# Kernel tuning notes

Measured on AMD Instinct MI355X. Metric: run time of the kernel, lower is better.

Reference implementation:

```python
import math
import jax
import jax.numpy as jnp
from jax import lax

D_MODEL = 2048
BATCH = 1
SEQ = 8192
DEPTH = 4

N_A_LAYERS = DEPTH // 2
N_B_LAYERS = DEPTH - N_A_LAYERS
RW_HEAD = 64
RW_HEADS = D_MODEL // RW_HEAD
LORA_DECAY = 96
LORA_A = 128
LORA_V = 64
LORA_G = 256
N_SHIFT_MIX = 6
GN_EPS = 64e-5
NSA_HEADS = 16
NSA_GROUPS = 4
NSA_REP = NSA_HEADS // NSA_GROUPS
NSA_HD = D_MODEL // NSA_HEADS
N_KV_PARTS = 6
CMP_STRIDE = 16
CMP_LEN = 2 * CMP_STRIDE
SEL_BLOCK = 64
SEL_TOP = 16
WINDOW = 512
QBLK = 128
N_BRANCH = 3
SEL_FORCE = 1e4
NEG_INF = -1e30
REL_BUCKETS = 32
REL_MAX_DIST = 128
D_FF = 4 * D_MODEL
NORM_EPS = 1e-6


def rmsnorm(x, g):
    xf = x.astype(jnp.float32)
    y = xf * lax.rsqrt(jnp.mean(xf * xf, axis=-1, keepdims=True) + NORM_EPS)
    return (y * g.astype(jnp.float32)).astype(x.dtype)


def t5_bucket(dist):
    n = jnp.maximum(dist, 0)
    max_exact = REL_BUCKETS // 2
    nf = jnp.maximum(n, 1).astype(jnp.float32)
    large = max_exact + (jnp.log(nf / max_exact) / math.log(REL_MAX_DIST / max_exact)
                         * (REL_BUCKETS - max_exact)).astype(jnp.int32)
    large = jnp.minimum(large, REL_BUCKETS - 1)
    return jnp.where(n < max_exact, n, large)


def sqrelu_mlp(xn, w_up, w_down):
    return jnp.square(jax.nn.relu(xn @ w_up)) @ w_down


def _rwkv7_step(S, inp):
    r, w, k, v, a, b = inp
    sa = jnp.einsum('bhij,bhj->bhi', S, a)
    S = S * w[:, :, None, :] + sa[..., None] * b[:, :, None, :] + v[..., None] * k[:, :, None, :]
    return S, jnp.einsum('bhij,bhj->bhi', S, r)


def rwkv7_time_mix(xn, mu, wr, wk, wv, wo, w0, w1, w2, a0, a1, a2, g1, g2,
                   k_k, k_a, r_k, lnx_w, lnx_b, v_first, v0, v1, v2):
    B, T, C = xn.shape
    H, N = RW_HEADS, RW_HEAD
    f32 = jnp.float32
    xx = jnp.pad(xn[:, :-1], ((0, 0), (1, 0), (0, 0))) - xn
    xr, xw, xk, xv, xa, xg = [xn + xx * mu[i] for i in range(N_SHIFT_MIX)]
    r = xr @ wr
    w = -jax.nn.softplus(-(w0 + jnp.tanh(xw @ w1) @ w2)) - 0.5
    k = xk @ wk
    v = xv @ wv
    if v_first is None:
        v_first = v
    else:
        v = v + (v_first - v) * jax.nn.sigmoid(v0 + (xv @ v1) @ v2)
    a = jax.nn.sigmoid(a0 + (xa @ a1) @ a2)
    g = jax.nn.sigmoid(xg @ g1) @ g2
    kk = (k * k_k).astype(f32).reshape(B, T, H, N)
    kk = kk * lax.rsqrt(jnp.maximum(jnp.sum(kk * kk, -1, keepdims=True), 1e-24))
    k = k * (1.0 + (a - 1.0) * k_a)

    def heads(u):
        return u.astype(f32).reshape(B, T, H, N)

    rf, kf, vf, af = heads(r), heads(k), heads(v), heads(a)
    decay = jnp.exp(-jnp.exp(heads(w)))
    xs = tuple(jnp.moveaxis(u, 1, 0) for u in (rf, decay, kf, vf, -kk, kk * af))
    S0 = jnp.zeros((B, H, N, N), f32)
    _, y = lax.scan(_rwkv7_step, S0, xs)
    y = jnp.moveaxis(y, 0, 1)
    mean = jnp.mean(y, -1, keepdims=True)
    var = jnp.mean(jnp.square(y - mean), -1, keepdims=True)
    y = ((y - mean) * lax.rsqrt(var + GN_EPS)).reshape(B, T, C) * lnx_w + lnx_b
    bonus = (jnp.sum(rf * kf * r_k, -1, keepdims=True) * vf).reshape(B, T, C)
    out = ((y + bonus) * g).astype(xn.dtype) @ wo
    return out, v_first


def compress_blocks(u, pe, w1, b1, w2):
    B, T, G, D = u.shape
    u16 = u.reshape(B, T // CMP_STRIDE, CMP_STRIDE, G, D)
    blocks = jnp.concatenate([u16[:, :-1], u16[:, 1:]], axis=2) + pe[None, None, :, None, :]
    flat = blocks.transpose(0, 1, 3, 2, 4).reshape(B, T // CMP_STRIDE - 1, G, CMP_LEN * D)
    return jax.nn.gelu(flat @ w1 + b1) @ w2


def nsa_shared_kv(h, kv_norm_g, w_kv, cmp_pe, cmp_w1, cmp_b1, cmp_w2):
    B, T, _ = h.shape
    G, D = NSA_GROUPS, NSA_HD
    kv = (rmsnorm(h, kv_norm_g) @ w_kv).reshape(B, T, N_KV_PARTS, G, D)
    kc = compress_blocks(kv[:, :, 0], cmp_pe[0], cmp_w1[0], cmp_b1[0], cmp_w2[0])
    vc = compress_blocks(kv[:, :, 1], cmp_pe[1], cmp_w1[1], cmp_b1[1], cmp_w2[1])
    n_s = T // SEL_BLOCK
    ks = kv[:, :, 2].reshape(B, n_s, SEL_BLOCK, G, D).transpose(0, 3, 1, 2, 4)
    vs = kv[:, :, 3].reshape(B, n_s, SEL_BLOCK, G, D).transpose(0, 3, 1, 2, 4)
    pad = ((0, 0), (WINDOW, 0), (0, 0), (0, 0))
    kw = jnp.pad(kv[:, :, 4], pad)
    vw = jnp.pad(kv[:, :, 5], pad)
    return kc, vc, ks, vs, kw, vw


def nsa_attention(hn, wq, wo, rel_bias, kc, vc, ks, vs, kw, vw):
    B, T, _ = hn.shape
    G, R, D = NSA_GROUPS, NSA_REP, NSA_HD
    f32 = jnp.float32
    n_c = kc.shape[1]
    n_s = ks.shape[2]
    top = min(SEL_TOP, n_s)
    n_qb = T // QBLK
    proj = hn @ wq
    q = (proj[..., :NSA_HEADS * D] * (D ** -0.5)).reshape(B, n_qb, QBLK, G, R, D).transpose(1, 0, 2, 3, 4, 5)
    gates = jax.nn.sigmoid(proj[..., NSA_HEADS * D:].astype(f32)).reshape(
        B, n_qb, QBLK, G, R, N_BRANCH).transpose(1, 0, 2, 3, 4, 5)
    table = rel_bias.astype(f32)
    table_g = table.reshape(REL_BUCKETS, G, R).transpose(1, 0, 2)
    cmp_end = jnp.arange(n_c) * CMP_STRIDE + (CMP_LEN - 1)
    blk_start = jnp.arange(n_s) * SEL_BLOCK
    overlap = (((cmp_end[:, None] - (CMP_LEN - 1)) <= (blk_start[None, :] + SEL_BLOCK - 1))
               & (cmp_end[:, None] >= blk_start[None, :])).astype(f32)
    b_idx = jnp.arange(B)[:, None, None, None]
    g_idx = jnp.arange(G)[None, :, None, None]
    sel_off = jnp.arange(SEL_BLOCK)

    def head_bias(dist):
        bias = table[t5_bucket(dist)]
        return bias.reshape(dist.shape + (G, R)).transpose(2, 3, 0, 1)

    def block(args):
        qb, gb, qi = args
        t = qi * QBLK + jnp.arange(QBLK)
        m_c = cmp_end[None, :] <= t[:, None]
        s_c = jnp.einsum('bqgrd,bcgd->bgrqc', qb, kc).astype(f32) + head_bias(t[:, None] - cmp_end[None, :])
        p_c = jnp.where(m_c, jax.nn.softmax(jnp.where(m_c, s_c, NEG_INF), axis=-1), 0.0)
        o_c = jnp.einsum('bgrqc,bcgd->bqgrd', p_c, vc)
        imp = jnp.einsum('bgrqc,cs->bgqs', p_c, overlap)
        blk_ok = blk_start[None, :] <= t[:, None]
        forced = (blk_start[None, :] == (t[:, None] // SEL_BLOCK) * SEL_BLOCK) | (blk_start[None, :] == 0)
        score = jnp.where(forced, SEL_FORCE, jnp.where(blk_ok, imp, -SEL_FORCE))
        _, idx = lax.top_k(score, top)
        k_sel = ks[b_idx, g_idx, idx]
        v_sel = vs[b_idx, g_idx, idx]
        dist_s = t[None, None, :, None, None] - (idx[..., None] * SEL_BLOCK + sel_off)
        m_s = dist_s >= 0
        bias_s = jnp.moveaxis(table_g[g_idx[..., None], t5_bucket(dist_s)], -1, 2)
        s_s = jnp.einsum('bqgrd,bgqkld->bgrqkl', qb, k_sel).astype(f32) + bias_s
        s_s = jnp.where(m_s[:, :, None], s_s, NEG_INF).reshape(B, G, R, QBLK, top * SEL_BLOCK)
        p_s = jax.nn.softmax(s_s, axis=-1).reshape(B, G, R, QBLK, top, SEL_BLOCK)
        o_s = jnp.einsum('bgrqkl,bgqkld->bqgrd', p_s, v_sel)
        kwb = lax.dynamic_slice_in_dim(kw, qi * QBLK, WINDOW + QBLK, axis=1)
        vwb = lax.dynamic_slice_in_dim(vw, qi * QBLK, WINDOW + QBLK, axis=1)
        kpos = qi * QBLK - WINDOW + jnp.arange(WINDOW + QBLK)
        dist_w = t[:, None] - kpos[None, :]
        m_w = (dist_w >= 0) & (dist_w < WINDOW) & (kpos[None, :] >= 0)
        s_w = jnp.einsum('bqgrd,bkgd->bgrqk', qb, kwb).astype(f32) + head_bias(dist_w)
        p_w = jax.nn.softmax(jnp.where(m_w, s_w, NEG_INF), axis=-1)
        o_w = jnp.einsum('bgrqk,bkgd->bqgrd', p_w, vwb)
        o = gb[..., 0:1] * o_c + gb[..., 1:2] * o_s + gb[..., 2:3] * o_w
        return o.astype(hn.dtype)

    out = lax.map(block, (q, gates, jnp.arange(n_qb)))
    out = out.transpose(1, 0, 2, 3, 4, 5).reshape(B, T, NSA_HEADS * D)
    return out @ wo


def setup_inputs(seed: int = 0) -> dict:
    key = jax.random.key(seed)
    keys = iter(jax.random.split(key, 48))
    f32 = jnp.float32

    def nrm(shape, scale):
        return jax.random.normal(next(keys), shape, f32) * scale

    def gain(shape):
        return 1.0 + 0.02 * jax.random.normal(next(keys), shape, f32)

    def unif(shape, lo, hi):
        return jax.random.uniform(next(keys), shape, f32, lo, hi)

    nA, nB, D = N_A_LAYERS, N_B_LAYERS, D_MODEL
    H, N = RW_HEADS, RW_HEAD
    HB, G, HD = NSA_HEADS, NSA_GROUPS, NSA_HD
    sD = D ** -0.5
    return {
        'x': nrm((BATCH, SEQ, D), 1.0),
        'a_norm_g': gain((nA, D)),
        'rw_mu': unif((nA, N_SHIFT_MIX, D), 0.0, 1.0),
        'rw_wr': nrm((nA, D, D), sD),
        'rw_wk': nrm((nA, D, D), sD),
        'rw_wv': nrm((nA, D, D), sD),
        'rw_wo': nrm((nA, D, D), 0.5 * sD),
        'rw_w0': unif((nA, D), -6.0, -1.0),
        'rw_w1': nrm((nA, D, LORA_DECAY), sD),
        'rw_w2': nrm((nA, LORA_DECAY, D), 0.1 * LORA_DECAY ** -0.5),
        'rw_a0': nrm((nA, D), 0.1),
        'rw_a1': nrm((nA, D, LORA_A), sD),
        'rw_a2': nrm((nA, LORA_A, D), 0.1 * LORA_A ** -0.5),
        'rw_v0': nrm((nA - 1, D), 0.1),
        'rw_v1': nrm((nA - 1, D, LORA_V), sD),
        'rw_v2': nrm((nA - 1, LORA_V, D), 0.1 * LORA_V ** -0.5),
        'rw_g1': nrm((nA, D, LORA_G), sD),
        'rw_g2': nrm((nA, LORA_G, D), LORA_G ** -0.5),
        'rw_kk': 0.85 + nrm((nA, D), 0.02),
        'rw_ka': gain((nA, D)),
        'rw_rk': nrm((nA, H, N), 0.1),
        'rw_lnx_w': gain((nA, D)),
        'rw_lnx_b': nrm((nA, D), 0.02),
        'kv_norm_g': gain((D,)),
        'w_kv': nrm((D, N_KV_PARTS * G * HD), sD),
        'cmp_pe': nrm((2, CMP_LEN, HD), 0.1),
        'cmp_w1': nrm((2, CMP_LEN * HD, HD), (CMP_LEN * HD) ** -0.5),
        'cmp_b1': nrm((2, HD), 0.02),
        'cmp_w2': nrm((2, HD, HD), HD ** -0.5),
        'b_norm_g': gain((nB, D)),
        'nsa_wq': nrm((nB, D, HB * HD + N_BRANCH * HB), sD),
        'nsa_wo': nrm((nB, HB * HD, D), 0.5 * (HB * HD) ** -0.5),
        'rel_bias': nrm((REL_BUCKETS, HB), 0.5),
        'm_norm_g': gain((DEPTH, D)),
        'mlp_up': nrm((DEPTH, D, D_FF), sD),
        'mlp_down': nrm((DEPTH, D_FF, D), 0.5 * D_FF ** -0.5),
        'final_norm_g': gain((D,)),
    }


def reference(x, a_norm_g, rw_mu, rw_wr, rw_wk, rw_wv, rw_wo, rw_w0, rw_w1, rw_w2,
              rw_a0, rw_a1, rw_a2, rw_v0, rw_v1, rw_v2, rw_g1, rw_g2, rw_kk, rw_ka, rw_rk,
              rw_lnx_w, rw_lnx_b, kv_norm_g, w_kv, cmp_pe, cmp_w1, cmp_b1, cmp_w2,
              b_norm_g, nsa_wq, nsa_wo, rel_bias, m_norm_g, mlp_up, mlp_down, final_norm_g):
    h = x
    v_first = None
    for layer in range(DEPTH):
        if layer < N_A_LAYERS:
            i = layer
# ... rest of the reference not shown
```

## Files before the change

### kernel.hip

```cpp
#include <hip/hip_runtime.h>
#include <hip/hip_cooperative_groups.h>
#include <cstdio>
namespace cg = cooperative_groups;

#define LAS __attribute__((address_space(3)))
#define GAS __attribute__((address_space(1)))
typedef unsigned short bf16_t;
typedef short bf16x8 __attribute__((ext_vector_type(8)));
typedef short bf16x4 __attribute__((ext_vector_type(4)));
typedef float f32x4 __attribute__((ext_vector_type(4)));
typedef float f32x2v __attribute__((ext_vector_type(2)));
typedef unsigned u32x2 __attribute__((ext_vector_type(2)));
typedef unsigned u32x4 __attribute__((ext_vector_type(4)));

constexpr int T = 8192, D = 2048, DFF = 8192;
constexpr size_t MiB = 1ull << 20;
constexpr size_t OFF_RW = 0, RW_STRIDE = 40 * MiB;
constexpr size_t RW_WR = 0, RW_WK = 8 * MiB, RW_WV = 16 * MiB, RW_WO = 24 * MiB, RW_W1 = 32 * MiB, RW_A1 = 33 * MiB, RW_V1 = 34 * MiB, RW_G1 = 35 * MiB,
                 RW_W2 = 36 * MiB, RW_A2 = 37 * MiB, RW_V2 = 38 * MiB, RW_G2 = 39 * MiB;
constexpr size_t OFF_WKV = 80 * MiB, OFF_CW1 = 92 * MiB, OFF_CW2 = 96 * MiB, OFF_WQ = 97 * MiB, WQ_STRIDE = 9 * MiB, OFF_NWO = 115 * MiB,
                 OFF_C1 = 131 * MiB, OFF_C1P = 131 * MiB + 65536, OFF_MLPW = 132 * MiB, OFF_H = 196 * MiB, OFF_S = 260 * MiB;
constexpr size_t OFF_X6 = OFF_S, OFF_R = OFF_S + 192 * MiB, OFF_W = OFF_R + 64 * MiB, OFF_K = OFF_W + 64 * MiB, OFF_V = OFF_K + 64 * MiB, OFF_VF = OFF_V + 64 * MiB,
                 OFF_NA = OFF_VF + 64 * MiB, OFF_AA = OFF_NA + 64 * MiB, OFF_TW = OFF_AA + 64 * MiB, OFF_TA = OFF_TW + 4 * MiB, OFF_TV = OFF_TA + 4 * MiB, OFF_TG = OFF_TV + 4 * MiB,
                 OFF_BON = OFF_TG + 4 * MiB, OFF_RW_END = OFF_BON + 1 * MiB;
constexpr size_t OFF_U = OFF_R, OFF_Y = OFF_X6 + 64 * MiB, OFF_G = OFF_X6 + 128 * MiB, OFF_Z = OFF_X6 + 32 * MiB, OFF_XN = OFF_X6;
constexpr size_t OFF_KVN = OFF_S, OFF_HN = OFF_S + 32 * MiB, OFF_KV = OFF_S + 64 * MiB, OFF_VTS = OFF_S + 112 * MiB, OFF_VTW = OFF_S + 120 * MiB, OFF_Q = OFF_S + 128 * MiB,
                 OFF_GATES = OFF_S + 160 * MiB, OFF_ACMP = OFF_S + 162 * MiB, OFF_HID = OFF_S + 194 * MiB, OFF_KC = OFF_S + 196 * MiB, OFF_VCT = OFF_S + 197 * MiB,
                 OFF_O = OFF_S + 198 * MiB, OFF_XN2 = OFF_S + 230 * MiB, OFF_U2 = OFF_S + 262 * MiB;
constexpr size_t OFF_MLPW2 = OFF_RW_END, WS_NEED = OFF_MLPW2 + 64 * MiB;
constexpr int LDS_BYTES = 138 * 1024, LDS_DESC = 0, LDS_JOBS = 5120, LDS_CONV = 7936, LDS_WORK = 9216;

struct Params { const float* in[37]; float* out; unsigned char* ws; };

__device__ __forceinline__ int ltid() { int t = threadIdx.x; asm volatile("" : "+v"(t)); return t; }
__device__ __forceinline__ unsigned cvt_pk_bf16(float lo, float hi) { unsigned r; asm volatile("v_cvt_pk_bf16_f32 %0, %1, %2" : "=v"(r) : "v"(lo), "v"(hi)); return r; }
__device__ __forceinline__ void store_bf4(bf16_t* p, f32x4 v) { u32x2 w; w.x = cvt_pk_bf16(v[0], v[1]); w.y = cvt_pk_bf16(v[2], v[3]); *(GAS u32x2*)p = w; }
__device__ __forceinline__ float wave_sum(float v) {
#pragma unroll
    for (int o = 32; o; o >>= 1) v += __shfl_xor(v, o);
    return v;
}
template <int CTRL> __device__ __forceinline__ float dpp_f(float x) { return __int_as_float(__builtin_amdgcn_update_dpp(0, __float_as_int(x), CTRL, 0xF, 0xF, true)); }
__device__ __forceinline__ float red16(float x) { x += dpp_f<0xB1>(x); x += dpp_f<0x4E>(x); x += dpp_f<0x141>(x); x += dpp_f<0x140>(x); return x; }
__device__ __forceinline__ float xmax4(float x) {
    auto a = __builtin_amdgcn_permlane16_swap(__float_as_uint(x), __float_as_uint(x), false, false);
    x = fmaxf(__uint_as_float(a[0]), __uint_as_float(a[1]));
    auto b = __builtin_amdgcn_permlane32_swap(__float_as_uint(x), __float_as_uint(x), false, false);
    return fmaxf(__uint_as_float(b[0]), __uint_as_float(b[1]));
}
__device__ __forceinline__ float xsum4(float x) {
    auto a = __builtin_amdgcn_permlane16_swap(__float_as_uint(x), __float_as_uint(x), false, false);
// ... 153 lines not shown
                const int kl = q + 4 * i;
                tl[(l15 * 4 + 0) * 34 + kl] = (unsigned short)(p01 & 0xffffu); tl[(l15 * 4 + 1) * 34 + kl] = (unsigned short)(p01 >> 16);
                tl[(l15 * 4 + 2) * 34 + kl] = (unsigned short)(p23 & 0xffffu); tl[(l15 * 4 + 3) * 34 + kl] = (unsigned short)(p23 >> 16);
            }
            wave_fence();
            const LAS unsigned* rp = (const LAS unsigned*)(tl + lane * 34);
#pragma unroll
            for (int j = 0; j < 4; ++j) { u32x4 w; w.x = rp[4 * j + 0]; w.y = rp[4 * j + 1]; w.z = rp[4 * j + 2]; w.w = rp[4 * j + 3]; *(GAS u32x4*)(dst + (size_t)(n0 + lane) * Kp + k0 + 8 * j) = w; }
            wave_fence();
        }
#undef CW_LOAD
    }
}

__device__ __forceinline__ void phase_scan(const float* __restrict__ R, const float* __restrict__ W, const float* __restrict__ Kb, const float* __restrict__ V,
                           const float* __restrict__ NA, const float* __restrict__ NB, float* __restrict__ Y, LAS unsigned char* lds, const LAS Conv* cv, int nconv) {
    const int wid = ltid() >> 6, lane = ltid() & 63, nb = gridDim.x;
    constexpr int CH = 16, BUF_F = CH * 320 + 64;
    if ((wid & 3) >= 2) {
        const int widx = (wid >> 2) * 2 + (wid & 1);
        conv_worker(cv, nconv, (int)blockIdx.x * 4 + widx, nb * 4, (LAS unsigned short*)(lds + 2 * (2 * BUF_F + 64) * 4) + widx * (64 * 34 + 32), lane);
        return;
    }
    if (wid >= 2) return;
    LAS float* wbase = (LAS float*)lds + wid * (2 * BUF_F + 64);
    LAS float* ybuf = wbase + 2 * BUF_F;
    const int rl = lane >> 4, cl = lane & 15;
    for (int u = (int)blockIdx.x + nb * wid; u < 512; u += nb * 2) {
        int head, rowgrp;
        if (nb == 256) { const int xcd = blockIdx.x & 7, slot = (blockIdx.x >> 3) + 32 * wid; head = xcd * 4 + (slot >> 4); rowgrp = slot & 15; }
        else { head = u >> 4; rowgrp = u & 15; }
        const int cbase = head * 64, rowbase = rowgrp * 4;
        const GAS float* arr[5] = {(const GAS float*)W, (const GAS float*)Kb, (const GAS float*)NA, (const GAS float*)NB, (const GAS float*)R};
        const GAS float* Vg = (const GAS float*)V; GAS float* Yg = (GAS float*)Y;
        f32x4 pre[20]; float prev;
#define SCAN_LOAD(t0) do { _Pragma("unroll") for (int a = 0; a < 5; ++a) _Pragma("unroll") for (int i = 0; i < 4; ++i) \
            pre[a * 4 + i] = *(const GAS f32x4*)(arr[a] + (size_t)((t0) + 4 * i + rl) * D + cbase + cl * 4); \
            prev = Vg[(size_t)((t0) + (lane >> 2)) * D + cbase + rowbase + (lane & 3)]; } while (0)
#define SCAN_STORE(buf) do { _Pragma("unroll") for (int a = 0; a < 5; ++a) _Pragma("unroll") for (int i = 0; i < 4; ++i) \
            *(LAS f32x4*)((buf) + ((4 * i + rl) * 5 + a) * 64 + cl * 4) = pre[a * 4 + i]; (buf)[CH * 320 + lane] = prev; } while (0)
        SCAN_LOAD(0);
        SCAN_STORE(wbase);
        wave_fence();
        f32x4 S = {0.f, 0.f, 0.f, 0.f};
        for (int c = 0; c < T / CH; ++c) {
            LAS float* cur = wbase + (c & 1) * BUF_F;
            LAS float* nxt = wbase + ((c + 1) & 1) * BUF_F;
            const bool more = (c + 1) < T / CH;
            if (more) SCAN_LOAD((c + 1) * CH);
            float yacc = 0.f;
            f32x4 w4, k4, a4, b4, r4; float v;
#define SCAN_RD(s_) do { const LAS float* sp = cur + (s_) * 320 + cl * 4; w4 = *(const LAS f32x4*)(sp); k4 = *(const LAS f32x4*)(sp + 64); a4 = *(const LAS f32x4*)(sp + 128); \
                b4 = *(const LAS f32x4*)(sp + 192); r4 = *(const LAS f32x4*)(sp + 256); v = cur[CH * 320 + (s_) * 4 + rl]; } while (0)
            SCAN_RD(0);
            f32x4 pr = r4;
#pragma unroll
            for (int s = 0; s < CH; ++s) {
                const f32x4 cw = w4, ck = k4, ca = a4, cb = b4, cr = r4; const float cv = v;
                if (s + 1 < CH) SCAN_RD(s + 1);
                __builtin_amdgcn_sched_barrier(0);
                f32x2v ta = (f32x2v){S[0], S[1]} * (f32x2v){ca[0], ca[1]}; ta = (f32x2v){S[2], S[3]} * (f32x2v){ca[2], ca[3]} + ta;
                f32x2v ty = (f32x2v){S[0], S[1]} * (f32x2v){pr[0], pr[1]}; ty = (f32x2v){S[2], S[3]} * (f32x2v){pr[2], pr[3]} + ty;
                float sa = ta[0] + ta[1];
                float y = ty[0] + ty[1];
                const f32x4 cc = S * cw + cv * ck;
                sa += dpp_f<0xB1>(sa); y += dpp_f<0xB1>(y);
                sa += dpp_f<0x4E>(sa); y += dpp_f<0x4E>(y);
                sa += dpp_f<0x141>(sa); y += dpp_f<0x141>(y);
                sa += dpp_f<0x140>(sa); y += dpp_f<0x140>(y);
                S = sa * cb + cc;
                if (s > 0) yacc = (cl == s - 1) ? y : yacc;
                pr = cr;
            }
            {
                float y = S[0] * pr[0] + S[1] * pr[1] + S[2] * pr[2] + S[3] * pr[3];
                y = red16(y);
                yacc = (cl == CH - 1) ? y : yacc;
            }
#undef SCAN_RD
            Yg[(size_t)(c * CH + cl) * D + cbase + rowbase + rl] = yacc;
            if (more) SCAN_STORE(nxt);
            wave_fence();
        }
#undef SCAN_LOAD
#undef SCAN_STORE
    }
}

enum { EP_F32 = 0, EP_BF16, EP_TANH, EP_SIGM, EP_RELU2, EP_RESID, EP_DECAY, EP_SIGB, EP_VMIX, EP_Q, EP_GELU };
struct Job { const bf16_t* A; const bf16_t* Bt; void* out; const float* aux; const float* aux2; int nM, nN, ldc, mode, ustart, pad0; };
struct Unit { int pm, pn, job; };
constexpr int BM = 256, BK = 64, HALF = 128, HTB = HALF * BK * 2;
__device__ __forceinline__ int lds_byte(int r, int c) { const int st = (r >> 4) * 2 + (c >> 5), rr = r & 15, cc = c & 31, ob = rr * 64 + cc * 2; return st * 1024 + (ob ^ (((ob >> 9) & 1) << 5)); }
__device__ __forceinline__ void stage_rc(int b, int& R, int& C) { const int st = b / 1024, sb = b % 1024, swz = sb ^ (((sb >> 9) & 1) << 5); R = (st >> 1) * 16 + swz / 64; C = (st & 1) * 32 + (swz % 64) / 2; }

__device__ __forceinline__ bool next_unit(const LAS Job* jobs, int nj, int total, int i, Unit& u) {
    const long L = (long)i * gridDim.x + blockIdx.x;
    if (L >= total) return false;
    int j = 0;
    for (int q = 1; q < nj; ++q) if ((int)L >= jobs[q].ustart) j = q;
// ... 344 lines not shown
    LAS float* lut = (LAS float*)lds;
    LAS float* impw = lut + 4 * 132;
    LAS float* comb = impw + 8 * 16 * 132;
    LAS unsigned* selm = (LAS unsigned*)(comb + 8 * 128);
    LAS int* clist = (LAS int*)(selm + 64 * 4);
    LAS unsigned char* kl = (LAS unsigned char*)(clist + 128);
    LAS unsigned char* vl = kl + KTILE_B;
    LAS unsigned char* kl1 = (LAS unsigned char*)impw;
    LAS unsigned char* vl1 = kl1 + KTILE_B;
    for (int idx = blockIdx.x; idx < 512; idx += gridDim.x) {
        const int tid = ltid(), wid = tid >> 6, lane = tid & 63, r = wid & 3, sub = wid >> 2, tok = lane & 15, q = lane >> 4;
        LAS float* myimp = impw + wid * 16 * 132;
        const LAS float* mylut = lut + r * 132;
        const int g = idx & 3, jj = idx >> 2, tt = (jj < 64) ? 127 - jj : jj - 64, h = g * 4 + r;
        __syncthreads();
        for (int e = tid; e < 4 * 129; e += 512) { const int rr = e / 129, n = e % 129; lut[rr * 132 + n] = ((const GAS float*)relb)[t5_bucket_dev(n) * 16 + g * 4 + rr]; }
        for (int half = 0; half < 2; ++half) {
            const int tt32 = tt * 2 + half;
            int t1[1]; t1[0] = tt32 * 32 + sub * 16 + tok;
            const int t = t1[0];
            __syncthreads();
            for (int e = lane; e < 16 * 132; e += 64) myimp[e] = 0.f;
            const int nch = ((2 * tt32) >> 6) + 1;
            if (tid < 128) clist[tid] = tid;
            __syncthreads();
            bf16x8 qf[1][4];
#pragma unroll
            for (int kk = 0; kk < 4; ++kk) qf[0][kk] = *(const GAS bf16x8*)(Q + (size_t)t * 2048 + h * 128 + kk * 32 + q * 8);
            f32x4 O[1][8]; float m[1], l[1];
            m[0] = -1e30f; l[0] = 0.f;
            run_branch<0, 1>(clist, nch, KC + (size_t)(g * 512) * 256, 256, VCT + g * 512, 2048, qf, m, l, O, t1, mylut, nullptr, 0.f, myimp, kl, vl, kl1, vl1, tid, lane);
            const float inv_l = l[0] > 0.f ? 1.f / l[0] : 0.f;
            l[0] = 0.f;
#pragma unroll
            for (int dt = 0; dt < 8; ++dt) O[0][dt] = (f32x4){0.f, 0.f, 0.f, 0.f};
            run_branch<1, 1>(clist, nch, KC + (size_t)(g * 512) * 256, 256, VCT + g * 512, 2048, qf, m, l, O, t1, mylut, nullptr, inv_l, myimp, kl, vl, kl1, vl1, tid, lane);
            { const float g0 = ((const GAS float*)GATES)[(size_t)t * 48 + g * 12 + r * 3 + 0];
#pragma unroll
              for (int dt = 0; dt < 8; ++dt) store_bf4(Oo + (size_t)t * 2048 + h * 128 + dt * 16 + q * 4, O[0][dt] * (inv_l * g0)); }
            __syncthreads();
            {
                LAS float* cb = comb + wid * 128;
                for (int i = 0; i < 4; ++i) {
                    const int tk = wid * 4 + i, sb = tk >> 4, row = tk & 15, tq = tt32 * 32 + tk, cur = tq >> 6;
                    float v0 = 0.f, v1 = 0.f;
#pragma unroll
                    for (int rr = 0; rr < 4; ++rr) { const LAS float* ip = impw + ((sb * 4 + rr) * 16 + row) * 132; v0 += ip[lane]; v1 += ip[lane + 64]; }
                    cb[lane] = v0; cb[lane + 64] = v1;
                    wave_fence();
                    bool sel0, sel1;
                    if (cur + 1 <= 16) { sel0 = lane <= cur; sel1 = false; }
                    else {
// ... 20 lines not shown
            unsigned u0 = 0, u1 = 0, u2 = 0, u3 = 0;
            for (int k = 0; k < 64; ++k) { u0 |= selm[k * 4 + 0]; u1 |= selm[k * 4 + 1]; u2 |= selm[k * 4 + 2]; u3 |= selm[k * 4 + 3]; }
            int n = 0;
            for (int s = 0; s <= smax; ++s) { const unsigned w = s < 32 ? u0 : (s < 64 ? u1 : (s < 96 ? u2 : u3)); if ((w >> (s & 31)) & 1u) clist[n++] = s; }
            clist[127] = n;
        }
        __syncthreads();
        const int nsel = clist[127];
        {
            const int th = sub;
            int t2[2]; t2[0] = tt * 64 + th * 32 + tok; t2[1] = t2[0] + 16;
            bf16x8 qf[2][4];
#pragma unroll
            for (int nt = 0; nt < 2; ++nt)
#pragma unroll
                for (int kk = 0; kk < 4; ++kk) qf[nt][kk] = *(const GAS bf16x8*)(Q + (size_t)t2[nt] * 2048 + h * 128 + kk * 32 + q * 8);
            f32x4 O[2][8]; float m[2], l[2];
            m[0] = -1e30f; m[1] = -1e30f; l[0] = 0.f; l[1] = 0.f;
#pragma unroll
            for (int nt = 0; nt < 2; ++nt)
#pragma unroll
                for (int dt = 0; dt < 8; ++dt) O[nt][dt] = (f32x4){0.f, 0.f, 0.f, 0.f};
            run_branch<2, 2>(clist, nsel, KV + 1024 + g * 128, 3072, VTS + (size_t)(g * 128) * 8192, 8192, qf, m, l, O, t2, mylut, selm + (th * 32 + tok) * 4, 0.f, myimp, kl, vl, kl1, vl1, tid, lane);
#pragma unroll
            for (int nt = 0; nt < 2; ++nt) {
                const float sc = l[nt] > 0.f ? ((const GAS float*)GATES)[(size_t)t2[nt] * 48 + g * 12 + r * 3 + 1] / l[nt] : 0.f;
#pragma unroll
                for (int dt = 0; dt < 8; ++dt) {
                    bf16_t* op = Oo + (size_t)t2[nt] * 2048 + h * 128 + dt * 16 + q * 4;
                    const u32x2 w = *(const GAS u32x2*)op;
                    f32x4 v = O[nt][dt] * sc;
                    v[0] += __uint_as_float(w.x << 16); v[1] += __uint_as_float(w.x & 0xffff0000u); v[2] += __uint_as_float(w.y << 16); v[3] += __uint_as_float(w.y & 0xffff0000u);
                    store_bf4(op, v);
                }
                __builtin_amdgcn_sched_barrier(0);
            }
            const int lo = (tt * 64 - 511 > 0 ? tt * 64 - 511 : 0) >> 6, hi = smax;
            if (tid <= hi - lo) clist[tid] = lo + tid;
            __syncthreads();
            m[0] = -1e30f; m[1] = -1e30f; l[0] = 0.f; l[1] = 0.f;
#pragma unroll
            for (int nt = 0; nt < 2; ++nt)
#pragma unroll
                for (int dt = 0; dt < 8; ++dt) O[nt][dt] = (f32x4){0.f, 0.f, 0.f, 0.f};
            run_branch<3, 2>(clist, hi - lo + 1, KV + 2048 + g * 128, 3072, VTW + (size_t)(g * 128) * 8192, 8192, qf, m, l, O, t2, mylut, nullptr, 0.f, myimp, kl, vl, kl1, vl1, tid, lane);
#pragma unroll
            for (int nt = 0; nt < 2; ++nt) {
                const float sc = l[nt] > 0.f ? ((const GAS float*)GATES)[(size_t)t2[nt] * 48 + g * 12 + r * 3 + 2] / l[nt] : 0.f;
#pragma unroll
                for (int dt = 0; dt < 8; ++dt) {
                    bf16_t* op = Oo + (size_t)t2[nt] * 2048 + h * 128 + dt * 16 + q * 4;
                    const u32x2 w = *(const GAS u32x2*)op;
                    f32x4 v = O[nt][dt] * sc;
                    v[0] += __uint_as_float(w.x << 16); v[1] += __uint_as_float(w.x & 0xffff0000u); v[2] += __uint_as_float(w.y << 16); v[3] += __uint_as_float(w.y & 0xffff0000u);
                    store_bf4(op, v);
                }
                __builtin_amdgcn_sched_barrier(0);
            }
        }
    }
}

enum { K_NC = 0, K_MIX, K_GEMM, K_PREP, K_SCAN, K_POST, K_IM2COL, K_ATTN };
#ifndef REP_KIND
#define REP_KIND (-1)
#endif
constexpr int NPH = 39, MAX_JOBS = 44, MAX_CONV = 40;
struct PhaseDesc { int kind, njobs, jfirst, total, K, lda, ldb, nconv, cfirst, sub, pad0, pad1; const void* ptr[10]; };
static_assert(sizeof(PhaseDesc) == 128 && NPH * 128 <= LDS_JOBS - LDS_DESC, "desc table");
static_assert(sizeof(Job) == 64 && MAX_JOBS * 64 <= LDS_CONV - LDS_JOBS, "job table");
static_assert(sizeof(Conv) == 32 && MAX_CONV * 32 <= LDS_WORK - LDS_CONV, "conv table");
struct Builder {
    LAS PhaseDesc* pd; LAS Job* jobs; LAS Conv* cv; int nph, nj, nc;
    __device__ __forceinline__ LAS PhaseDesc* phase(int kind) {
        __builtin_amdgcn_sched_barrier(0);
        LAS PhaseDesc* d = pd + nph; ++nph;
        d->kind = kind; d->njobs = 0; d->jfirst = nj; d->total = 0; d->K = D; d->lda = D; d->ldb = D; d->nconv = 0; d->cfirst = nc; d->sub = 0; d->pad0 = (kind == K_PREP) ? 0 : 1; d->pad1 = 0;
#pragma unroll
        for (int i = 0; i < 10; ++i) d->ptr[i] = nullptr;
        return d;
    }
    __device__ __forceinline__ void job(LAS PhaseDesc* d, const void* A, const void* Bt, void* out, const void* aux, const void* aux2, int nM, int nN, int ldc, int mode) {
// ... 80 lines not shown
        float* Vcur = (i == 0) ? VFb : Vb;
        asm volatile("" : "+v"(ws)); d = b.phase(K_MIX); d->ptr[0] = H; d->ptr[1] = PIN(1) + (size_t)i * D; d->ptr[2] = PIN(2) + (size_t)i * 6 * D; d->ptr[3] = X6;
        asm volatile("" : "+v"(ws)); d = b.phase(K_GEMM);
        b.job(d, X6 + 0 * XS, wb + RW_WR, Rb, nullptr, nullptr, 32, 8, D, EP_F32);
        b.job(d, X6 + 2 * XS, wb + RW_WK, Kb, nullptr, nullptr, 32, 8, D, EP_F32);
        b.job(d, X6 + 3 * XS, wb + RW_WV, Vcur, nullptr, nullptr, 32, 8, D, EP_F32);
        b.job(d, X6 + 1 * XS, wb + RW_W1, TW, nullptr, nullptr, 32, 1, 256, EP_TANH);
        b.job(d, X6 + 4 * XS, wb + RW_A1, TA, nullptr, nullptr, 32, 1, 256, EP_BF16);
        b.job(d, X6 + 5 * XS, wb + RW_G1, TG, nullptr, nullptr, 32, 1, 256, EP_SIGM);
        if (i == 1) b.job(d, X6 + 3 * XS, wb + RW_V1, TV, nullptr, nullptr, 32, 1, 256, EP_BF16);
        asm volatile("" : "+v"(ws)); d = b.phase(K_GEMM); d->K = 256; d->lda = 256; d->ldb = 256;
        b.job(d, TW, wb + RW_W2, Wb, PIN(7) + (size_t)i * D, nullptr, 32, 8, D, EP_DECAY);
        b.job(d, TA, wb + RW_A2, AAb, PIN(10) + (size_t)i * D, nullptr, 32, 8, D, EP_SIGB);
        b.job(d, TG, wb + RW_G2, Gb, nullptr, nullptr, 32, 8, D, EP_F32);
        if (i == 1) b.job(d, TV, wb + RW_V2, Vb, PIN(13), VFb, 32, 8, D, EP_VMIX);
        asm volatile("" : "+v"(ws)); d = b.phase(K_PREP); d->ptr[0] = Rb; d->ptr[1] = Kb; d->ptr[2] = AAb; d->ptr[3] = NAb; d->ptr[4] = BONb;
        d->ptr[5] = PIN(18) + (size_t)i * D; d->ptr[6] = PIN(19) + (size_t)i * D; d->ptr[7] = PIN(20) + (size_t)i * D;
        asm volatile("" : "+v"(ws)); d = b.phase(K_SCAN); d->ptr[0] = Rb; d->ptr[1] = Wb; d->ptr[2] = Kb; d->ptr[3] = Vcur; d->ptr[4] = NAb; d->ptr[5] = AAb; d->ptr[6] = Yb;
        b.conv(d, PIN(34) + (size_t)i * D * DFF, D, DFF, UPT, D, DFF);
        b.conv(d, PIN(35) + (size_t)i * DFF * D, DFF, D, DNT, DFF, D);
        if (i == 0) {
            {
                unsigned char* w2 = ws + OFF_RW + RW_STRIDE;
                b.conv(d, PIN(3) + (size_t)D * D, D, D, w2 + RW_WR, D, D);
                b.conv(d, PIN(4) + (size_t)D * D, D, D, w2 + RW_WK, D, D);
                b.conv(d, PIN(5) + (size_t)D * D, D, D, w2 + RW_WV, D, D);
                b.conv(d, PIN(6) + (size_t)D * D, D, D, w2 + RW_WO, D, D);
                b.conv(d, PIN(8) + (size_t)D * 96, D, 96, w2 + RW_W1, D, 256);
                b.conv(d, PIN(11) + (size_t)D * 128, D, 128, w2 + RW_A1, D, 256);
                b.conv(d, PIN(16) + (size_t)D * 256, D, 256, w2 + RW_G1, D, 256);
                b.conv(d, PIN(9) + (size_t)96 * D, 96, D, w2 + RW_W2, 256, D);
                b.conv(d, PIN(12) + (size_t)128 * D, 128, D, w2 + RW_A2, 256, D);
                b.conv(d, PIN(17) + (size_t)256 * D, 256, D, w2 + RW_G2, 256, D);
// ... 182 lines not shown
            for (int c = 0; c < nconv; ++c) {
                const LAS Conv* cc = (const LAS Conv*)(lds0 + LDS_CONV) + cfirst + c;
                convT(uptr(cc->src), __builtin_amdgcn_readfirstlane(cc->K), __builtin_amdgcn_readfirstlane(cc->N), uptr(cc->dst), __builtin_amdgcn_readfirstlane(cc->Kp),
                      __builtin_amdgcn_readfirstlane(cc->Np), (LAS float*)lds, off);
            }
        } else if (kind == K_MIX) {
            phase_mix(uptr((const float*)d->ptr[0]), uptr((const float*)d->ptr[1]), uptr((const float*)d->ptr[2]), uptr((bf16_t*)d->ptr[3]));
        } else if (kind == K_GEMM) {
            gemm_phase(lds, (const LAS Job*)(lds0 + LDS_JOBS) + __builtin_amdgcn_readfirstlane(d->jfirst), __builtin_amdgcn_readfirstlane(d->njobs), __builtin_amdgcn_readfirstlane(d->total),
                       __builtin_amdgcn_readfirstlane(d->K), __builtin_amdgcn_readfirstlane(d->lda), __builtin_amdgcn_readfirstlane(d->ldb));
        } else if (kind == K_PREP) {
            phase_prep(uptr((const float*)d->ptr[0]), uptr((float*)d->ptr[1]), uptr((float*)d->ptr[2]), uptr((float*)d->ptr[3]), uptr((float*)d->ptr[4]),
                       uptr((const float*)d->ptr[5]), uptr((const float*)d->ptr[6]), uptr((const float*)d->ptr[7]));
        } else if (kind == K_SCAN) {
            phase_scan(uptr((const float*)d->ptr[0]), uptr((const float*)d->ptr[1]), uptr((const float*)d->ptr[2]), uptr((const float*)d->ptr[3]), uptr((const float*)d->ptr[4]),
                       uptr((const float*)d->ptr[5]), uptr((float*)d->ptr[6]), lds, (const LAS Conv*)(lds0 + LDS_CONV) + __builtin_amdgcn_readfirstlane(d->cfirst), __builtin_amdgcn_readfirstlane(d->nconv));
        } else if (kind == K_POST) {
            phase_post(uptr((const float*)d->ptr[0]), uptr((const float*)d->ptr[1]), uptr((const float*)d->ptr[2]), uptr((const float*)d->ptr[3]), uptr((const float*)d->ptr[4]),
                       uptr((const float*)d->ptr[5]), uptr((bf16_t*)d->ptr[6]));
        } else if (kind == K_IM2COL) {
            const bf16_t* KV = uptr((const bf16_t*)d->ptr[0]); bf16_t* ACMP = uptr((bf16_t*)d->ptr[1]);
            for (size_t i = (size_t)bid * 512 + tid; i < (size_t)2 * 2048 * 512; i += (size_t)nb * 512) {
                const int k8 = (int)(i & 511), row = (int)((i >> 9) & 2047), q = (int)(i >> 20);
                const int c = row & 511, g = row >> 9, k = k8 * 8, l = k >> 7, dd = k & 127;
                u32x4 v = {0u, 0u, 0u, 0u};
                if (c < 511) v = *(const u32x4*)(KV + (size_t)(16 * c + l) * 3072 + q * 512 + g * 128 + dd);
                *(u32x4*)(ACMP + ((size_t)q * 2048 + row) * 4096 + k) = v;
            }
            if (bid == 0) {
                const int q = tid >> 8, n = tid & 255;
                float s = 0.f;
// ... 34 lines not shown
```

Before: 7.588 ms.

## Fuse RWKV prep into scan via producer/consumer waves with LDS flags

Removes the separate K_PREP phase (and its grid-wide barrier) by computing the kk normalisation, k' mixing, a·kk and bonus terms inside the scan. Two producer waves load R/W/K/AA/V from global, derive the scan operands, write them into double-buffered LDS, and signal readiness via LDS flags. Two consumer waves wait on those flags and run the sequential state recurrence. The conv workers drop from four waves to two. This cuts a global round trip and a phase sync, at the cost of spin-wait synchronisation and fewer waves left for the overlapped weight conversion. Several GAS address-space casts are also removed elsewhere.

New measurement: 7.348 ms. -3.2%, faster.

```diff
diff --git a/kernel.hip b/kernel.hip
--- a/kernel.hip
+++ b/kernel.hip
@@ -34,7 +34,7 @@
 
 __device__ __forceinline__ int ltid() { int t = threadIdx.x; asm volatile("" : "+v"(t)); return t; }
 __device__ __forceinline__ unsigned cvt_pk_bf16(float lo, float hi) { unsigned r; asm volatile("v_cvt_pk_bf16_f32 %0, %1, %2" : "=v"(r) : "v"(lo), "v"(hi)); return r; }
-__device__ __forceinline__ void store_bf4(bf16_t* p, f32x4 v) { u32x2 w; w.x = cvt_pk_bf16(v[0], v[1]); w.y = cvt_pk_bf16(v[2], v[3]); *(GAS u32x2*)p = w; }
+__device__ __forceinline__ void store_bf4(bf16_t* p, f32x4 v) { u32x2 w; w.x = cvt_pk_bf16(v[0], v[1]); w.y = cvt_pk_bf16(v[2], v[3]); *(u32x2*)p = w; }
 __device__ __forceinline__ float wave_sum(float v) {
 #pragma unroll
     for (int o = 32; o; o >>= 1) v += __shfl_xor(v, o);
@@ -218,76 +218,103 @@
 }
 
 __device__ __forceinline__ void phase_scan(const float* __restrict__ R, const float* __restrict__ W, const float* __restrict__ Kb, const float* __restrict__ V,
-                           const float* __restrict__ NA, const float* __restrict__ NB, float* __restrict__ Y, LAS unsigned char* lds, const LAS Conv* cv, int nconv) {
+                           const float* __restrict__ AA, const float* __restrict__ k_k, float* __restrict__ Y, const float* __restrict__ k_a, const float* __restrict__ r_k,
+                           float* __restrict__ BON, LAS unsigned char* lds, const LAS Conv* cv, int nconv) {
     const int wid = ltid() >> 6, lane = ltid() & 63, nb = gridDim.x;
     constexpr int CH = 16, BUF_F = CH * 320 + 64;
-    if ((wid & 3) >= 2) {
-        const int widx = (wid >> 2) * 2 + (wid & 1);
-        conv_worker(cv, nconv, (int)blockIdx.x * 4 + widx, nb * 4, (LAS unsigned short*)(lds + 2 * (2 * BUF_F + 64) * 4) + widx * (64 * 34 + 32), lane);
+    volatile LAS int* flags = (volatile LAS int*)(lds + 2 * (2 * BUF_F) * 4);
+    if (ltid() < 8) flags[ltid()] = 0;
+    __syncthreads();
+    if (wid >= 6) {
+        const int widx = wid - 6;
+        conv_worker(cv, nconv, (int)blockIdx.x * 2 + widx, nb * 2, (LAS unsigned short*)(lds + 2 * (2 * BUF_F) * 4 + 64) + widx * (64 * 34 + 32), lane);
         return;
     }
-    if (wid >= 2) return;
-    LAS float* wbase = (LAS float*)lds + wid * (2 * BUF_F + 64);
-    LAS float* ybuf = wbase + 2 * BUF_F;
+    if (wid >= 4) return;
+    const int p = wid & 1;
+    LAS float* wbase = (LAS float*)lds + p * (2 * BUF_F);
+    volatile LAS int* ready = flags + p * 4; volatile LAS int* done = flags + p * 4 + 2;
     const int rl = lane >> 4, cl = lane & 15;
-    for (int u = (int)blockIdx.x + nb * wid; u < 512; u += nb * 2) {
+    for (int u = (int)blockIdx.x + nb * p; u < 512; u += nb * 2) {
         int head, rowgrp;
-        if (nb == 256) { const int xcd = blockIdx.x & 7, slot = (blockIdx.x >> 3) + 32 * wid; head = xcd * 4 + (slot >> 4); rowgrp = slot & 15; }
+        if (nb == 256) { const int xcd = blockIdx.x & 7, slot = (blockIdx.x >> 3) + 32 * p; head = xcd * 4 + (slot >> 4); rowgrp = slot & 15; }
         else { head = u >> 4; rowgrp = u & 15; }
         const int cbase = head * 64, rowbase = rowgrp * 4;
-        const GAS float* arr[5] = {(const GAS float*)W, (const GAS float*)Kb, (const GAS float*)NA, (const GAS float*)NB, (const GAS float*)R};
-        const GAS float* Vg = (const GAS float*)V; GAS float* Yg = (GAS float*)Y;
-        f32x4 pre[20]; float prev;
-#define SCAN_LOAD(t0) do { _Pragma("unroll") for (int a = 0; a < 5; ++a) _Pragma("unroll") for (int i = 0; i < 4; ++i) \
-            pre[a * 4 + i] = *(const GAS f32x4*)(arr[a] + (size_t)((t0) + 4 * i + rl) * D + cbase + cl * 4); \
-            prev = Vg[(size_t)((t0) + (lane >> 2)) * D + cbase + rowbase + (lane & 3)]; } while (0)
-#define SCAN_STORE(buf) do { _Pragma("unroll") for (int a = 0; a < 5; ++a) _Pragma("unroll") for (int i = 0; i < 4; ++i) \
-            *(LAS f32x4*)((buf) + ((4 * i + rl) * 5 + a) * 64 + cl * 4) = pre[a * 4 + i]; (buf)[CH * 320 + lane] = prev; } while (0)
-        SCAN_LOAD(0);
-        SCAN_STORE(wbase);
-        wave_fence();
-        f32x4 S = {0.f, 0.f, 0.f, 0.f};
-        for (int c = 0; c < T / CH; ++c) {
-            LAS float* cur = wbase + (c & 1) * BUF_F;
-            LAS float* nxt = wbase + ((c + 1) & 1) * BUF_F;
-            const bool more = (c + 1) < T / CH;
-            if (more) SCAN_LOAD((c + 1) * CH);
-            float yacc = 0.f;
-            f32x4 w4, k4, a4, b4, r4; float v;
+        const int ubase = ((u - (int)blockIdx.x - nb * p) / (nb * 2)) * (T / CH / 2);
+        if (wid >= 2) {
+            const GAS float* arr[4] = {(const GAS float*)W, (const GAS float*)Kb, (const GAS float*)AA, (const GAS float*)R};
+            const GAS float* Vg = (const GAS float*)V;
+            const f32x4 kk4 = *(const GAS f32x4*)(k_k + cbase + cl * 4), ka4 = *(const GAS f32x4*)(k_a + cbase + cl * 4), rk4 = *(const GAS f32x4*)(r_k + cbase + cl * 4);
+            f32x4 pre[16]; float prev;
+#define SCAN_LOAD(t0) do { _Pragma("unroll") for (int a = 0; a < 4; ++a) _Pragma("unroll") for (int i = 0; i < 4; ++i) \
+                pre[a * 4 + i] = *(const GAS f32x4*)(arr[a] + (size_t)((t0) + 4 * i + rl) * D + cbase + cl * 4); \
+                prev = Vg[(size_t)((t0) + (lane >> 2)) * D + cbase + rowbase + (lane & 3)]; } while (0)
+            SCAN_LOAD(0);
+            for (int c = 0; c < T / CH; ++c) {
+                const int b = c & 1;
+                LAS float* buf = wbase + b * BUF_F;
+                while (done[b] < ubase + (c >> 1)) __builtin_amdgcn_s_sleep(1);
+                asm volatile("" ::: "memory");
+                const int t0 = c * CH;
+#pragma unroll
+                for (int i = 0; i < 4; ++i) {
+                    const f32x4 w_ = pre[0 + i], k_ = pre[4 + i], a_ = pre[8 + i], r_ = pre[12 + i];
+                    f32x4 kk_ = k_ * kk4; const float ss_ = red16(kk_[0] * kk_[0] + kk_[1] * kk_[1] + kk_[2] * kk_[2] + kk_[3] * kk_[3]);
+                    kk_ = kk_ * rsqrtf(fmaxf(ss_, 1e-24f));
+                    const f32x4 kp_ = k_ * (1.f + (a_ - 1.f) * ka4); const f32x4 rk_ = r_ * kp_ * rk4;
+                    const float bon_ = red16(rk_[0] + rk_[1] + rk_[2] + rk_[3]);
+                    LAS float* sp_ = buf + ((4 * i + rl) * 5) * 64 + cl * 4;
+                    *(LAS f32x4*)(sp_) = w_; *(LAS f32x4*)(sp_ + 64) = kp_; *(LAS f32x4*)(sp_ + 128) = -kk_; *(LAS f32x4*)(sp_ + 192) = kk_ * a_; *(LAS f32x4*)(sp_ + 256) = r_;
+                    if (rowgrp == 0 && cl == 0) ((GAS float*)BON)[(size_t)(t0 + 4 * i + rl) * 32 + head] = bon_;
+                }
+                buf[CH * 320 + lane] = prev;
+                if (c + 1 < T / CH) SCAN_LOAD((c + 1) * CH);
+                asm volatile("s_waitcnt lgkmcnt(0)" ::: "memory");
+                if (lane == 0) ready[b] = ubase + (c >> 1) + 1;
+            }
+#undef SCAN_LOAD
+        } else {
+            GAS float* Yg = (GAS float*)Y;
+            f32x4 S = {0.f, 0.f, 0.f, 0.f};
+            for (int c = 0; c < T / CH; ++c) {
+                const int b = c & 1;
+                LAS float* cur = wbase + b * BUF_F;
+                while (ready[b] < ubase + (c >> 1) + 1) __builtin_amdgcn_s_sleep(1);
+                asm volatile("" ::: "memory");
+                float yacc = 0.f;
+                f32x4 w4, k4, a4, b4, r4; float v;
 #define SCAN_RD(s_) do { const LAS float* sp = cur + (s_) * 320 + cl * 4; w4 = *(const LAS f32x4*)(sp); k4 = *(const LAS f32x4*)(sp + 64); a4 = *(const LAS f32x4*)(sp + 128); \
-                b4 = *(const LAS f32x4*)(sp + 192); r4 = *(const LAS f32x4*)(sp + 256); v = cur[CH * 320 + (s_) * 4 + rl]; } while (0)
-            SCAN_RD(0);
-            f32x4 pr = r4;
-#pragma unroll
-            for (int s = 0; s < CH; ++s) {
-                const f32x4 cw = w4, ck = k4, ca = a4, cb = b4, cr = r4; const float cv = v;
-                if (s + 1 < CH) SCAN_RD(s + 1);
-                __builtin_amdgcn_sched_barrier(0);
-                f32x2v ta = (f32x2v){S[0], S[1]} * (f32x2v){ca[0], ca[1]}; ta = (f32x2v){S[2], S[3]} * (f32x2v){ca[2], ca[3]} + ta;
-                f32x2v ty = (f32x2v){S[0], S[1]} * (f32x2v){pr[0], pr[1]}; ty = (f32x2v){S[2], S[3]} * (f32x2v){pr[2], pr[3]} + ty;
-                float sa = ta[0] + ta[1];
-                float y = ty[0] + ty[1];
-                const f32x4 cc = S * cw + cv * ck;
-                sa += dpp_f<0xB1>(sa); y += dpp_f<0xB1>(y);
-                sa += dpp_f<0x4E>(sa); y += dpp_f<0x4E>(y);
-                sa += dpp_f<0x141>(sa); y += dpp_f<0x141>(y);
-                sa += dpp_f<0x140>(sa); y += dpp_f<0x140>(y);
-                S = sa * cb + cc;
-                if (s > 0) yacc = (cl == s - 1) ? y : yacc;
-                pr = cr;
-            }
-            {
-                float y = S[0] * pr[0] + S[1] * pr[1] + S[2] * pr[2] + S[3] * pr[3];
-                y = red16(y);
-                yacc = (cl == CH - 1) ? y : yacc;
-            }
+                    b4 = *(const LAS f32x4*)(sp + 192); r4 = *(const LAS f32x4*)(sp + 256); v = cur[CH * 320 + (s_) * 4 + rl]; } while (0)
+                SCAN_RD(0);
+                f32x4 pr = r4;
+#pragma unroll
+                for (int s = 0; s < CH; ++s) {
+                    const f32x4 cw = w4, ck = k4, ca = a4, cb = b4, cr = r4; const float cv = v;
+                    if (s + 1 < CH) SCAN_RD(s + 1);
+                    __builtin_amdgcn_sched_barrier(0);
+                    f32x2v ta = (f32x2v){S[0], S[1]} * (f32x2v){ca[0], ca[1]}; ta = (f32x2v){S[2], S[3]} * (f32x2v){ca[2], ca[3]} + ta;
+                    f32x2v ty = (f32x2v){S[0], S[1]} * (f32x2v){pr[0], pr[1]}; ty = (f32x2v){S[2], S[3]} * (f32x2v){pr[2], pr[3]} + ty;
+                    float sa = ta[0] + ta[1];
+                    float y = ty[0] + ty[1];
+                    const f32x4 cc = S * cw + cv * ck;
+                    sa += dpp_f<0xB1>(sa); y += dpp_f<0xB1>(y);
+                    sa += dpp_f<0x4E>(sa); y += dpp_f<0x4E>(y);
+                    sa += dpp_f<0x141>(sa); y += dpp_f<0x141>(y);
+                    sa += dpp_f<0x140>(sa); y += dpp_f<0x140>(y);
+                    S = sa * cb + cc;
+                    if (s > 0) yacc = (cl == s - 1) ? y : yacc;
+                    pr = cr;
+                    if (s == CH - 1) { asm volatile("s_waitcnt lgkmcnt(0)" ::: "memory"); if (lane == 0) done[b] = ubase + (c >> 1) + 1; }
+                }
+                {
+                    float y = S[0] * pr[0] + S[1] * pr[1] + S[2] * pr[2] + S[3] * pr[3];
+                    y = red16(y);
+                    yacc = (cl == CH - 1) ? y : yacc;
+                }
 #undef SCAN_RD
-            Yg[(size_t)(c * CH + cl) * D + cbase + rowbase + rl] = yacc;
-            if (more) SCAN_STORE(nxt);
-            wave_fence();
-        }
-#undef SCAN_LOAD
-#undef SCAN_STORE
+                Yg[(size_t)(c * CH + cl) * D + cbase + rowbase + rl] = yacc;
+            }
+        }
     }
 }
 
@@ -662,7 +689,7 @@
         const LAS float* mylut = lut + r * 132;
         const int g = idx & 3, jj = idx >> 2, tt = (jj < 64) ? 127 - jj : jj - 64, h = g * 4 + r;
         __syncthreads();
-        for (int e = tid; e < 4 * 129; e += 512) { const int rr = e / 129, n = e % 129; lut[rr * 132 + n] = ((const GAS float*)relb)[t5_bucket_dev(n) * 16 + g * 4 + rr]; }
+        for (int e = tid; e < 4 * 129; e += 512) { const int rr = e / 129, n = e % 129; lut[rr * 132 + n] = relb[t5_bucket_dev(n) * 16 + g * 4 + rr]; }
         for (int half = 0; half < 2; ++half) {
             const int tt32 = tt * 2 + half;
             int t1[1]; t1[0] = tt32 * 32 + sub * 16 + tok;
@@ -674,7 +701,7 @@
             __syncthreads();
             bf16x8 qf[1][4];
 #pragma unroll
-            for (int kk = 0; kk < 4; ++kk) qf[0][kk] = *(const GAS bf16x8*)(Q + (size_t)t * 2048 + h * 128 + kk * 32 + q * 8);
+            for (int kk = 0; kk < 4; ++kk) qf[0][kk] = *(const bf16x8*)(Q + (size_t)t * 2048 + h * 128 + kk * 32 + q * 8);
             f32x4 O[1][8]; float m[1], l[1];
             m[0] = -1e30f; l[0] = 0.f;
             run_branch<0, 1>(clist, nch, KC + (size_t)(g * 512) * 256, 256, VCT + g * 512, 2048, qf, m, l, O, t1, mylut, nullptr, 0.f, myimp, kl, vl, kl1, vl1, tid, lane);
@@ -683,7 +710,7 @@
 #pragma unroll
             for (int dt = 0; dt < 8; ++dt) O[0][dt] = (f32x4){0.f, 0.f, 0.f, 0.f};
             run_branch<1, 1>(clist, nch, KC + (size_t)(g * 512) * 256, 256, VCT + g * 512, 2048, qf, m, l, O, t1, mylut, nullptr, inv_l, myimp, kl, vl, kl1, vl1, tid, lane);
-            { const float g0 = ((const GAS float*)GATES)[(size_t)t * 48 + g * 12 + r * 3 + 0];
+            { const float g0 = GATES[(size_t)t * 48 + g * 12 + r * 3 + 0];
 #pragma unroll
               for (int dt = 0; dt < 8; ++dt) store_bf4(Oo + (size_t)t * 2048 + h * 128 + dt * 16 + q * 4, O[0][dt] * (inv_l * g0)); }
             __syncthreads();
@@ -734,7 +761,7 @@
 #pragma unroll
             for (int nt = 0; nt < 2; ++nt)
 #pragma unroll
-                for (int kk = 0; kk < 4; ++kk) qf[nt][kk] = *(const GAS bf16x8*)(Q + (size_t)t2[nt] * 2048 + h * 128 + kk * 32 + q * 8);
+                for (int kk = 0; kk < 4; ++kk) qf[nt][kk] = *(const bf16x8*)(Q + (size_t)t2[nt] * 2048 + h * 128 + kk * 32 + q * 8);
             f32x4 O[2][8]; float m[2], l[2];
             m[0] = -1e30f; m[1] = -1e30f; l[0] = 0.f; l[1] = 0.f;
 #pragma unroll
@@ -744,11 +771,11 @@
             run_branch<2, 2>(clist, nsel, KV + 1024 + g * 128, 3072, VTS + (size_t)(g * 128) * 8192, 8192, qf, m, l, O, t2, mylut, selm + (th * 32 + tok) * 4, 0.f, myimp, kl, vl, kl1, vl1, tid, lane);
 #pragma unroll
             for (int nt = 0; nt < 2; ++nt) {
-                const float sc = l[nt] > 0.f ? ((const GAS float*)GATES)[(size_t)t2[nt] * 48 + g * 12 + r * 3 + 1] / l[nt] : 0.f;
+                const float sc = l[nt] > 0.f ? GATES[(size_t)t2[nt] * 48 + g * 12 + r * 3 + 1] / l[nt] : 0.f;
 #pragma unroll
                 for (int dt = 0; dt < 8; ++dt) {
                     bf16_t* op = Oo + (size_t)t2[nt] * 2048 + h * 128 + dt * 16 + q * 4;
-                    const u32x2 w = *(const GAS u32x2*)op;
+                    const u32x2 w = *(const u32x2*)op;
                     f32x4 v = O[nt][dt] * sc;
                     v[0] += __uint_as_float(w.x << 16); v[1] += __uint_as_float(w.x & 0xffff0000u); v[2] += __uint_as_float(w.y << 16); v[3] += __uint_as_float(w.y & 0xffff0000u);
                     store_bf4(op, v);
@@ -766,11 +793,11 @@
             run_branch<3, 2>(clist, hi - lo + 1, KV + 2048 + g * 128, 3072, VTW + (size_t)(g * 128) * 8192, 8192, qf, m, l, O, t2, mylut, nullptr, 0.f, myimp, kl, vl, kl1, vl1, tid, lane);
 #pragma unroll
             for (int nt = 0; nt < 2; ++nt) {
-                const float sc = l[nt] > 0.f ? ((const GAS float*)GATES)[(size_t)t2[nt] * 48 + g * 12 + r * 3 + 2] / l[nt] : 0.f;
+                const float sc = l[nt] > 0.f ? GATES[(size_t)t2[nt] * 48 + g * 12 + r * 3 + 2] / l[nt] : 0.f;
 #pragma unroll
                 for (int dt = 0; dt < 8; ++dt) {
                     bf16_t* op = Oo + (size_t)t2[nt] * 2048 + h * 128 + dt * 16 + q * 4;
-                    const u32x2 w = *(const GAS u32x2*)op;
+                    const u32x2 w = *(const u32x2*)op;
                     f32x4 v = O[nt][dt] * sc;
                     v[0] += __uint_as_float(w.x << 16); v[1] += __uint_as_float(w.x & 0xffff0000u); v[2] += __uint_as_float(w.y << 16); v[3] += __uint_as_float(w.y & 0xffff0000u);
                     store_bf4(op, v);
@@ -785,7 +812,7 @@
 #ifndef REP_KIND
 #define REP_KIND (-1)
 #endif
-constexpr int NPH = 39, MAX_JOBS = 44, MAX_CONV = 40;
+constexpr int NPH = 37, MAX_JOBS = 44, MAX_CONV = 40;
 struct PhaseDesc { int kind, njobs, jfirst, total, K, lda, ldb, nconv, cfirst, sub, pad0, pad1; const void* ptr[10]; };
 static_assert(sizeof(PhaseDesc) == 128 && NPH * 128 <= LDS_JOBS - LDS_DESC, "desc table");
 static_assert(sizeof(Job) == 64 && MAX_JOBS * 64 <= LDS_CONV - LDS_JOBS, "job table");
@@ -896,9 +923,8 @@
         b.job(d, TA, wb + RW_A2, AAb, PIN(10) + (size_t)i * D, nullptr, 32, 8, D, EP_SIGB);
         b.job(d, TG, wb + RW_G2, Gb, nullptr, nullptr, 32, 8, D, EP_F32);
         if (i == 1) b.job(d, TV, wb + RW_V2, Vb, PIN(13), VFb, 32, 8, D, EP_VMIX);
-        asm volatile("" : "+v"(ws)); d = b.phase(K_PREP); d->ptr[0] = Rb; d->ptr[1] = Kb; d->ptr[2] = AAb; d->ptr[3] = NAb; d->ptr[4] = BONb;
-        d->ptr[5] = PIN(18) + (size_t)i * D; d->ptr[6] = PIN(19) + (size_t)i * D; d->ptr[7] = PIN(20) + (size_t)i * D;
-        asm volatile("" : "+v"(ws)); d = b.phase(K_SCAN); d->ptr[0] = Rb; d->ptr[1] = Wb; d->ptr[2] = Kb; d->ptr[3] = Vcur; d->ptr[4] = NAb; d->ptr[5] = AAb; d->ptr[6] = Yb;
+        asm volatile("" : "+v"(ws)); d = b.phase(K_SCAN); d->ptr[0] = Rb; d->ptr[1] = Wb; d->ptr[2] = Kb; d->ptr[3] = Vcur; d->ptr[4] = AAb; d->ptr[5] = PIN(18) + (size_t)i * D; d->ptr[6] = Yb;
+        d->ptr[7] = PIN(19) + (size_t)i * D; d->ptr[8] = PIN(20) + (size_t)i * D; d->ptr[9] = BONb;
         b.conv(d, PIN(34) + (size_t)i * D * DFF, D, DFF, UPT, D, DFF);
         b.conv(d, PIN(35) + (size_t)i * DFF * D, DFF, D, DNT, DFF, D);
         if (i == 0) {
@@ -1111,7 +1137,8 @@
                        uptr((const float*)d->ptr[5]), uptr((const float*)d->ptr[6]), uptr((const float*)d->ptr[7]));
         } else if (kind == K_SCAN) {
             phase_scan(uptr((const float*)d->ptr[0]), uptr((const float*)d->ptr[1]), uptr((const float*)d->ptr[2]), uptr((const float*)d->ptr[3]), uptr((const float*)d->ptr[4]),
-                       uptr((const float*)d->ptr[5]), uptr((float*)d->ptr[6]), lds, (const LAS Conv*)(lds0 + LDS_CONV) + __builtin_amdgcn_readfirstlane(d->cfirst), __builtin_amdgcn_readfirstlane(d->nconv));
+                       uptr((const float*)d->ptr[5]), uptr((float*)d->ptr[6]), uptr((const float*)d->ptr[7]), uptr((const float*)d->ptr[8]), uptr((float*)d->ptr[9]), lds,
+                       (const LAS Conv*)(lds0 + LDS_CONV) + __builtin_amdgcn_readfirstlane(d->cfirst), __builtin_amdgcn_readfirstlane(d->nconv));
         } else if (kind == K_POST) {
             phase_post(uptr((const float*)d->ptr[0]), uptr((const float*)d->ptr[1]), uptr((const float*)d->ptr[2]), uptr((const float*)d->ptr[3]), uptr((const float*)d->ptr[4]),
                        uptr((const float*)d->ptr[5]), uptr((bf16_t*)d->ptr[6]));
```
